# Kernel optimization log

Hardware: AMD Instinct MI355X
Metric: run time of the kernel (lower is better)

Reference implementation:

```python
"""One post-norm (DeepNorm) layer of a bidirectional hybrid encoder trunk.

The layer has a single mixer sub-layer with two parallel token-mixer branches.
Both branches read the same normalised residual stream through ONE combined
input projection whose columns are partitioned among:
  * branch A: multi-head latent attention (DeepSeek-V3 style: low-rank query,
    low-rank compressed KV, decoupled shared rotary key), dense and
    bidirectional, swept in 128-query blocks;
  * branch B: dilated sliding-window attention (LongNet-style mixture of
    dilations). Three head groups use (window, dilation) = (128,1), (512,4),
    (2048,16). Each query attends to itself and to keys gathered by stride at
    distances d, 2d, ... up to window/2 on each side. The groups' outputs are
    combined per position by their softmax denominators. T5 relative-position
    bias (32 log-spaced buckets per head, one table shared by all layers) is
    added to these logits;
  * a SiLU gate path per branch (Mamba-block-style widening);
  * a per-channel sigmoid merge gate per branch (Griffin-style merge).
Each branch is projected to D_MODEL, the branches are merged by their sigmoid
gates, and one output projection follows. Residual update:
  x <- LayerNorm(alpha * x + sublayer(x)),  alpha = (2*DEPTH)^(1/4).

Inputs:  x (BATCH, SEQ, D_MODEL) float32 plus parameters (see setup_inputs).
Output:  (BATCH, SEQ, D_MODEL).
"""
import math
import jax, jax.numpy as jnp
from jax import lax
import numpy as np

D_MODEL = 4096
BATCH = 1
SEQ = 8192
DEPTH = 1

MLA_HEADS = 16
Q_LORA_RANK = 1024
KV_LORA_RANK = 512
QK_NOPE_DIM = 128
QK_ROPE_DIM = 64
QK_HEAD_DIM = QK_NOPE_DIM + QK_ROPE_DIM
V_HEAD_DIM = 128
MLA_WIDTH = MLA_HEADS * V_HEAD_DIM
ROPE_THETA = 10000.0
Q_BLOCK = 128

DIL_GROUPS = ((128, 1), (512, 4), (2048, 16))
N_DIL_GROUPS = 3
DSWA_HEADS_PER_GROUP = 8
DSWA_HEADS = N_DIL_GROUPS * DSWA_HEADS_PER_GROUP
DSWA_HEAD_DIM = 128
DSWA_QKV_WIDTH = DSWA_HEADS * DSWA_HEAD_DIM
DSWA_WIDTH = DSWA_HEADS_PER_GROUP * DSWA_HEAD_DIM

REL_BUCKETS = 32
REL_MAX_DISTANCE = 1024

DEEPNORM_ALPHA = (2.0 * DEPTH) ** 0.25
DEEPNORM_BETA = (8.0 * DEPTH) ** -0.25
LN_EPS = 1e-5
RMS_EPS = 1e-6
NEG_INF = -1e30

IN_SPLITS = (
    Q_LORA_RANK,
    KV_LORA_RANK + QK_ROPE_DIM,
    DSWA_QKV_WIDTH,
    DSWA_QKV_WIDTH,
    DSWA_QKV_WIDTH,
    MLA_WIDTH,
    DSWA_WIDTH,
    D_MODEL,
    D_MODEL,
)
IN_WIDTH = sum(IN_SPLITS)
IN_OFFSETS = tuple(int(v) for v in np.cumsum(IN_SPLITS)[:-1])
DSWA_V_START = IN_OFFSETS[3]
DSWA_V_END = IN_OFFSETS[4]


def layer_norm(x, g, b):
    xf = x.astype(jnp.float32)
    mu = jnp.mean(xf, axis=-1, keepdims=True)
    xc = xf - mu
    var = jnp.mean(xc * xc, axis=-1, keepdims=True)
    return (xc * lax.rsqrt(var + LN_EPS) * g.astype(jnp.float32) + b.astype(jnp.float32)).astype(x.dtype)


def rms_norm(x, g):
    xf = x.astype(jnp.float32)
    y = xf * lax.rsqrt(jnp.mean(xf * xf, axis=-1, keepdims=True) + RMS_EPS)
    return (y * g.astype(jnp.float32)).astype(x.dtype)


def rope(t, cos, sin):
    half = t.shape[-1] // 2
    t1 = t[..., :half].astype(jnp.float32)
    t2 = t[..., half:].astype(jnp.float32)
    return jnp.concatenate([t1 * cos - t2 * sin, t2 * cos + t1 * sin], axis=-1).astype(t.dtype)


def t5_bucket(rel):
    nb = REL_BUCKETS // 2
    max_exact = nb // 2
    n = jnp.abs(rel)
    nf = jnp.maximum(n, 1).astype(jnp.float32)
    large = max_exact + (jnp.log(nf / max_exact) / math.log(REL_MAX_DISTANCE / max_exact)
                         * (nb - max_exact)).astype(jnp.int32)
    large = jnp.minimum(large, nb - 1)
    return jnp.where(rel > 0, nb, 0) + jnp.where(n < max_exact, n, large)


def mla_attention(q_a, kv_a, q_a_norm_g, w_q_b, kv_a_norm_g, w_kv_b):
    B, S, _ = q_a.shape
    q = (rms_norm(q_a, q_a_norm_g) @ w_q_b).reshape(B, S, MLA_HEADS, QK_HEAD_DIM)
    q_nope, q_pe = q[..., :QK_NOPE_DIM], q[..., QK_NOPE_DIM:]
    c_kv, k_pe = kv_a[..., :KV_LORA_RANK], kv_a[..., KV_LORA_RANK:]
    kv = (rms_norm(c_kv, kv_a_norm_g) @ w_kv_b).reshape(B, S, MLA_HEADS, QK_NOPE_DIM + V_HEAD_DIM)
    k_nope, v = kv[..., :QK_NOPE_DIM], kv[..., QK_NOPE_DIM:]

    pos = jnp.arange(S, dtype=jnp.float32)
    inv_freq = 1.0 / (ROPE_THETA ** (jnp.arange(0, QK_ROPE_DIM, 2, dtype=jnp.float32) / QK_ROPE_DIM))
    ang = pos[:, None] * inv_freq[None, :]
    cos, sin = jnp.cos(ang), jnp.sin(ang)
    q_pe = rope(q_pe, cos[None, :, None, :], sin[None, :, None, :])
    k_pe = rope(k_pe, cos[None], sin[None])

    scale = QK_HEAD_DIM ** -0.5
    n_blk = S // Q_BLOCK

    def to_blocks(t):
        return jnp.moveaxis(t.reshape(B, n_blk, Q_BLOCK, t.shape[2], t.shape[3]), 1, 0)

    def attend(blk):
        qn_b, qp_b = blk
        s = (jnp.einsum('bqhd,bkhd->bhqk', qn_b, k_nope)
             + jnp.einsum('bqhd,bkd->bhqk', qp_b, k_pe)).astype(jnp.float32) * scale
        p = jax.nn.softmax(s, axis=-1)
        return jnp.einsum('bhqk,bkhd->bqhd', p.astype(v.dtype), v)

    o = lax.map(attend, (to_blocks(q_nope), to_blocks(q_pe)))
    return jnp.moveaxis(o, 0, 1).reshape(B, S, MLA_WIDTH)


def dilated_band_attention(q, k, v, bias_tab, window, dil):
    B, S, H, Dh = q.shape
    half = window // (2 * dil)
    L = -(-S // (half * dil)) * half
    nb = L // half
    Sp = L * dil
    pad = ((0, 0), (0, Sp - S), (0, 0), (0, 0))

    def to_res(t):
        return jnp.pad(t, pad).reshape(B, L, dil, H, Dh).transpose(0, 2, 1, 3, 4)

    def band(t):
        widths = [(0, 0), (0, 0), (half, half)] + [(0, 0)] * (t.ndim - 3)
        tb = jnp.pad(t, widths).reshape(t.shape[:2] + (nb + 2, half) + t.shape[3:])
        return jnp.concatenate([tb[:, :, :-2], tb[:, :, 1:-1], tb[:, :, 2:]], axis=3)

    qr = to_res(q).reshape(B, dil, nb, half, H, Dh)
    kb = band(to_res(k))
    vb = band(to_res(v))
    valid = (jnp.arange(Sp) < S).reshape(L, dil).T[None]
    kvalid = band(valid)

    steps = jnp.arange(3 * half)[None, :] - half - jnp.arange(half)[:, None]
    in_band = jnp.abs(steps) <= half
    bias = jnp.transpose(bias_tab[t5_bucket(steps * dil)], (2, 0, 1)).astype(jnp.float32)

    s = jnp.einsum('brnqhd,brnkhd->brnhqk', qr, kb).astype(jnp.float32) * (Dh ** -0.5) + bias
    mask = in_band & kvalid[:, :, :, None, None, :]
    s = jnp.where(mask, s, NEG_INF)
    m = jnp.max(s, axis=-1, keepdims=True)
    p = jnp.exp(s - m)
    den = jnp.sum(p, axis=-1, keepdims=True)
    o = jnp.einsum('brnhqk,brnkhd->brnqhd', (p / den).astype(v.dtype), vb)
    lse = (m + jnp.log(den))[..., 0]

    o = o.reshape(B, dil, L, H, Dh).transpose(0, 2, 1, 3, 4).reshape(B, Sp, H, Dh)[:, :S]
    lse = lse.transpose(0, 1, 2, 4, 3).reshape(B, dil, L, H).transpose(0, 2, 1, 3).reshape(B, Sp, H)[:, :S]
    return o, lse


def dilated_mixture(dq, dk, dv, rel_bias):
    B, S, _ = dq.shape
    q = dq.reshape(B, S, DSWA_HEADS, DSWA_HEAD_DIM)
    k = dk.reshape(B, S, DSWA_HEADS, DSWA_HEAD_DIM)
    v = dv.reshape(B, S, DSWA_HEADS, DSWA_HEAD_DIM)
    outs, lses = [], []
    for g, (window, dil) in enumerate(DIL_GROUPS):
        hs = slice(g * DSWA_HEADS_PER_GROUP, (g + 1) * DSWA_HEADS_PER_GROUP)
        o, lse = dilated_band_attention(q[:, :, hs], k[:, :, hs], v[:, :, hs], rel_bias[:, hs], window, dil)
        outs.append(o)
        lses.append(lse)
    w = jax.nn.softmax(jnp.stack(lses, axis=0), axis=0)
    mix = jnp.sum(w[..., None] * jnp.stack(outs, axis=0).astype(jnp.float32), axis=0)
    return mix.astype(dq.dtype).reshape(B, S, DSWA_WIDTH)


def setup_inputs(seed: int = 0) -> dict:
    key = jax.random.key(seed)
    ks = jax.random.split(key, 16)
    f32 = jnp.float32
    x = jax.random.normal(ks[0], (BATCH, SEQ, D_MODEL), f32)
    emb_ln_g = 1.0 + 0.02 * jax.random.normal(ks[1], (D_MODEL,), f32)
    emb_ln_b = 0.02 * jax.random.normal(ks[2], (D_MODEL,), f32)
    rel_bias = 0.5 * jax.random.normal(ks[3], (REL_BUCKETS, DSWA_HEADS), f32)
    col_scale = jnp.ones((IN_WIDTH,), f32).at[DSWA_V_START:DSWA_V_END].set(DEEPNORM_BETA)
    w_in = jax.random.normal(ks[4], (DEPTH, D_MODEL, IN_WIDTH), f32) * (D_MODEL ** -0.5) * col_scale
    q_a_norm_g = 1.0 + 0.02 * jax.random.normal(ks[5], (DEPTH, Q_LORA_RANK), f32)
    w_q_b = jax.random.normal(ks[6], (DEPTH, Q_LORA_RANK, MLA_HEADS * QK_HEAD_DIM), f32) * (Q_LORA_RANK ** -0.5)
    kv_a_norm_g = 1.0 + 0.02 * jax.random.normal(ks[7], (DEPTH, KV_LORA_RANK), f32)
    kv_col_scale = jnp.tile(jnp.concatenate([jnp.ones((QK_NOPE_DIM,), f32),
                                             jnp.full((V_HEAD_DIM,), DEEPNORM_BETA, f32)]), MLA_HEADS)
    w_kv_b = (jax.random.normal(ks[8], (DEPTH, KV_LORA_RANK, MLA_HEADS * (QK_NOPE_DIM + V_HEAD_DIM)), f32)
              * (KV_LORA_RANK ** -0.5) * kv_col_scale)
    w_o_mla = jax.random.normal(ks[9], (DEPTH, MLA_WIDTH, D_MODEL), f32) * (MLA_WIDTH ** -0.5) * DEEPNORM_BETA
    w_o_dswa = jax.random.normal(ks[10], (DEPTH, DSWA_WIDTH, D_MODEL), f32) * (DSWA_WIDTH ** -0.5) * DEEPNORM_BETA
    w_out = jax.random.normal(ks[11], (DEPTH, D_MODEL, D_MODEL), f32) * (D_MODEL ** -0.5) * DEEPNORM_BETA
    ln_g = 1.0 + 0.02 * jax.random.normal(ks[12], (DEPTH, D_MODEL), f32)
    ln_b = 0.02 * jax.random.normal(ks[13], (DEPTH, D_MODEL), f32)
    return {"x": x, "emb_ln_g": emb_ln_g, "emb_ln_b": emb_ln_b, "rel_bias": rel_bias,
            "w_in": w_in, "q_a_norm_g": q_a_norm_g, "w_q_b": w_q_b, "kv_a_norm_g": kv_a_norm_g,
            "w_kv_b": w_kv_b, "w_o_mla": w_o_mla, "w_o_dswa": w_o_dswa, "w_out": w_out,
            "ln_g": ln_g, "ln_b": ln_b}


def reference(x, emb_ln_g, emb_ln_b, rel_bias, w_in, q_a_norm_g, w_q_b, kv_a_norm_g,
              w_kv_b, w_o_mla, w_o_dswa, w_out, ln_g, ln_b):
    h = layer_norm(x, emb_ln_g, emb_ln_b)
    for l in range(DEPTH):
        proj = h @ w_in[l]
        q_a, kv_a, dq, dk, dv, g_mla, g_dswa, r_mla, r_dswa = jnp.split(proj, IN_OFFSETS, axis=-1)
        a = mla_attention(q_a, kv_a, q_a_norm_g[l], w_q_b[l], kv_a_norm_g[l], w_kv_b[l])
        y_mla = (a * jax.nn.silu(g_mla)) @ w_o_mla[l]
        b = dilated_mixture(dq, dk, dv, rel_bias)
        y_dswa = (b * jax.nn.silu(g_dswa)) @ w_o_dswa[l]
        merged = jax.nn.sigmoid(r_mla) * y_mla + jax.nn.sigmoid(r_dswa) * y_dswa
        out = merged @ w_out[l]
        h = layer_norm(DEEPNORM_ALPHA * h + out, ln_g[l], ln_b[l])
    return h
```

## Files before the change

### kernel.hip

```cpp
#include <hip/hip_runtime.h>
#include <hip/hip_cooperative_groups.h>
#include <cstdio>
#include <cstdint>
#include <cmath>
namespace cg = cooperative_groups;

constexpr int SEQ = 8192, DM = 4096;
constexpr int LDP = 22272;
constexpr int C_QA = 0, C_CKV = 1024, C_DQ = 1536, C_DK = 4608, C_DV = 7680, C_GMLA = 10752, C_GDSWA = 12800, C_RMLA = 13824, C_RDSWA = 17920, C_KPE = 22016;
constexpr int IN_W = 22080;
constexpr float LOG2E = 1.4426950408889634f;
constexpr float QS_D = 0.08838834764831845f * LOG2E;
constexpr float QS_M = 0.07216878364870323f * LOG2E;
constexpr float ALPHA = 1.189207115002721f;
constexpr float LN_EPS = 1e-5f, RMS_EPS = 1e-6f;
constexpr float Q8_SC = 64.f, K8_SC = 16.f;
constexpr float A_SC = 256.f, B_SC = 128.f, T_SC = 512.f, W_OM_SC = 1024.f, W_OD_SC = 1024.f, W_OUT_SC = 2048.f;

__device__ __forceinline__ int opaque_tid() { int t = threadIdx.x; asm volatile("" : "+v"(t)); return t; }

namespace pg8 {
#define PG8_LAS __attribute__((address_space(3)))
typedef unsigned short bf16_t;
typedef short bf16x8 __attribute__((ext_vector_type(8)));
typedef float f32x4 __attribute__((ext_vector_type(4)));
typedef unsigned u32x4 __attribute__((ext_vector_type(4)));
constexpr int BM = 256, BK = 64, HALF = 128, HTB = HALF * BK * 2  , STAGE_BYTES = 8 * HTB, NXCD = 8, WGM = 8;

__host__ __device__ __forceinline__ int lds_byte(int r, int c) { const int st = (r >> 4) * 2 + (c >> 5), rr = r & 15, cc = c & 31, ob = rr * 64 + cc * 2; return st * 1024 + (ob ^ (((ob >> 9) & 1) << 5)); }
__host__ __device__ __forceinline__ void stage_rc(int b, int& R, int& C) { const int st = b / 1024, sb = b % 1024, swz = sb ^ (((sb >> 9) & 1) << 5); R = (st >> 1) * 16 + swz / 64; C = (st & 1) * 32 + (swz % 64) / 2; }
__host__ __device__ __forceinline__ int perm32(int rho) { const int n = rho >> 4, i = rho & 15; return 8 * (i >> 2) + 4 * n + (i & 3); }

struct Unit { int pm, pn; };
struct Gemm { const bf16_t* A; const bf16_t* Bt; int M, N, K, lda, ldb; };

struct StaticOrder {
    int nM, nN, nwg, G, c;
    __host__ __device__ void init(int M, int N, int G_, int c_) { nM = M / BM; nN = N / BM; nwg = nM * nN; G = G_; c = c_; }
    __host__ __device__ bool next(int i, Unit& u) const {
        const long L = (long)i * G + c; if (L >= nwg) return false;
        int wgid = (int)L; { const int q = nwg / NXCD, r = nwg % NXCD, xcd = wgid % NXCD, off = wgid / NXCD; wgid = (xcd < r ? xcd * (q + 1) : r * (q + 1) + (xcd - r) * q) + off; }
        const int nig = WGM * nN, gid = wgid / nig, fm = gid * WGM, gsz = (nM - fm) < WGM ? (nM - fm) : WGM;
        u.pm = fm + ((wgid % nig) % gsz); u.pn = (wgid % nig) / gsz; return true;
    }
    __device__ __forceinline__ void a_ready(const Unit&) const {}
    __device__ __forceinline__ void done(const Unit&) const {}
};


// ... 45 lines not shown
        else if (pn < 54) body<1>(acc, u, wr, wc, fr, fq, osc, nullptr);
        else if (pn < 86) body<2>(acc, u, wr, wc, fr, fq, osc, nullptr);
        else if (wc < 2) {
            const int row0 = u.pm * BM + wr * 64 + fr, c0 = wc * 32 + 8 * fq;
#pragma unroll
            for (int ai = 0; ai < 2; ++ai)
#pragma unroll
                for (int m = 0; m < 4; ++m) { const int row = row0 + ai * HALF + m * 16; f32x4 v0 = acc[ai][0][m][0] * osc, v1 = acc[ai][0][m][1] * osc;
                    const f32x4* cs = (const f32x4*)(rope + (size_t)row * 64 + c0); rope8(v0, v1, cs[0], cs[1]);
                    v0 = v0 * K8_SC; v1 = v1 * K8_SC; const i32x2 w8 = {cvt4_fp8(v0[0], v0[1], v0[2], v0[3]), cvt4_fp8(v1[0], v1[1], v1[2], v1[3])};
#pragma unroll
                    for (int hh = 0; hh < 16; ++hh) *(i32x2*)((unsigned char*)kpe + ((size_t)hh * SEQ + row) * 256 + 128 + c0) = w8; }
        }
    }
};
struct EpiQ {
    static constexpr bool PERM = true, AFTER_DRAIN = false;
    bf16_t* q; const float* rss; const float* rope;
    __device__ __forceinline__ void operator()(const f32x4 (&acc)[2][2][4][2], const Unit& u, int wr, int wc, int fr, int fq) const {
        const int row0 = u.pm * BM + wr * 64 + fr, col0 = u.pn * BM + wc * 32 + 8 * fq;
        const int cw0 = col0 % 192, cw1 = (col0 + HALF) % 192;
#pragma unroll
        for (int ai = 0; ai < 2; ++ai)
#pragma unroll
            for (int m = 0; m < 4; ++m) { const int row = row0 + ai * HALF + m * 16; const float sc = QS_M / sqrtf(rss[row] * (1.f / 1024.f) + RMS_EPS);
#pragma unroll
                for (int bj = 0; bj < 2; ++bj) { f32x4 v0 = acc[ai][bj][m][0] * sc, v1 = acc[ai][bj][m][1] * sc; const int cw = bj ? cw1 : cw0;
                    if (cw >= 128) { const f32x4* cs = (const f32x4*)(rope + (size_t)row * 64 + (cw - 128)); rope8(v0, v1, cs[0], cs[1]); }
                    v0 = v0 * Q8_SC; v1 = v1 * Q8_SC; *(i32x2*)((unsigned char*)q + (size_t)row * 3072 + col0 + bj * HALF) = (i32x2){cvt4_fp8(v0[0], v0[1], v0[2], v0[3]), cvt4_fp8(v1[0], v1[1], v1[2], v1[3])}; } }
    }
};
struct EpiKV {
    static constexpr bool PERM = true, AFTER_DRAIN = false;
    bf16_t* kv; const float* rss; unsigned char* k8;
    __device__ __forceinline__ void operator()(const f32x4 (&acc)[2][2][4][2], const Unit& u, int wr, int wc, int fr, int fq) const {
        const int row0 = u.pm * BM + wr * 64 + fr, col0 = u.pn * BM + wc * 32 + 8 * fq;
#pragma unroll
        for (int ai = 0; ai < 2; ++ai)
#pragma unroll
            for (int m = 0; m < 4; ++m) { const int row = row0 + ai * HALF + m * 16; const float sc = 1.f / sqrtf(rss[row] * (1.f / 512.f) + RMS_EPS);
                { const f32x4 k0v = acc[ai][0][m][0] * (sc * K8_SC), k1v = acc[ai][0][m][1] * (sc * K8_SC);
                  *(i32x2*)(k8 + ((size_t)u.pn * SEQ + row) * 256 + wc * 32 + 8 * fq) = (i32x2){cvt4_fp8(k0v[0], k0v[1], k0v[2], k0v[3]), cvt4_fp8(k1v[0], k1v[1], k1v[2], k1v[3])}; }
                *(u32x4*)(kv + (size_t)row * 4096 + col0 + HALF) = pack8(acc[ai][1][m][0] * sc, acc[ai][1][m][1] * sc); }
    }
};
template <int PASS> struct EpiY {
    static constexpr bool PERM = true, AFTER_DRAIN = false;
    bf16_t* T; const bf16_t* gate; unsigned char* T8;
    __device__ __forceinline__ void operator()(const f32x4 (&acc)[2][2][4][2], const Unit& u, int wr, int wc, int fr, int fq) const {
        const int row0 = u.pm * BM + wr * 64 + fr, col0 = u.pn * BM + wc * 32 + 8 * fq;
        constexpr float osc = PASS == 0 ? 1.f / (A_SC * W_OM_SC) : 1.f / (B_SC * W_OD_SC), tsc = T_SC;
#pragma unroll
        for (int ai = 0; ai < 2; ++ai)
#pragma unroll
            for (int m = 0; m < 4; ++m) { const int row = row0 + ai * HALF + m * 16;
#pragma unroll
                for (int bj = 0; bj < 2; ++bj) { const u32x4 gw = *(const u32x4*)(gate + (size_t)row * LDP + col0 + bj * HALF); bf16_t* tp = T + (size_t)row * 4096 + col0 + bj * HALF;
                    f32x4 v0 = acc[ai][bj][m][0] * osc, v1 = acc[ai][bj][m][1] * osc;
                    v0 = v0 * (f32x4){bflo(gw.x), bfhi(gw.x), bflo(gw.y), bfhi(gw.y)}; v1 = v1 * (f32x4){bflo(gw.z), bfhi(gw.z), bflo(gw.w), bfhi(gw.w)};
                    if (PASS == 0) { *(u32x4*)tp = pack8(v0, v1); }
                    else { const u32x4 tw = *(const u32x4*)tp; v0 = (v0 + (f32x4){bflo(tw.x), bfhi(tw.x), bflo(tw.y), bfhi(tw.y)}) * tsc; v1 = (v1 + (f32x4){bflo(tw.z), bfhi(tw.z), bflo(tw.w), bfhi(tw.w)}) * tsc;
                        *(i32x2*)(T8 + (size_t)row * 4096 + col0 + bj * HALF) = (i32x2){cvt4_fp8(v0[0], v0[1], v0[2], v0[3]), cvt4_fp8(v1[0], v1[1], v1[2], v1[3])}; } } }
    }
};
struct EpiOut {
    static constexpr bool PERM = false, AFTER_DRAIN = false;
    const float* x; const float* stats; const float* g; const float* b; float* out; float osc;
    __device__ __forceinline__ void operator()(const f32x4 (&acc)[2][2][4][2], const Unit& u, int wr, int wc, int fr, int fq) const {
        const int row0 = u.pm * BM + wr * 64 + fr, col0 = u.pn * BM + wc * 32 + 4 * fq;
#pragma unroll
        for (int bj = 0; bj < 2; ++bj)
#pragma unroll
            for (int n = 0; n < 2; ++n) { const int col = col0 + bj * HALF + n * 16; const f32x4 gv = *(const f32x4*)(g + col) * ALPHA, bv = *(const f32x4*)(b + col) * ALPHA;
#pragma unroll
                for (int ai = 0; ai < 2; ++ai)
#pragma unroll
// ... 178 lines not shown
#define PK4(P, BASE, OUT) do { unsigned a0 = cvtpk(P[BASE + 0], P[BASE + 1]), a1 = cvtpk(P[BASE + 2], P[BASE + 3]);   \
    unsigned b0 = cvtpk(P[BASE + 4], P[BASE + 5]), b1 = cvtpk(P[BASE + 6], P[BASE + 7]);                              \
    auto r0 = __builtin_amdgcn_permlane32_swap(a0, b0, false, false); auto r1 = __builtin_amdgcn_permlane32_swap(a1, b1, false, false); \
    u32x4 w = {r0[0], r1[0], r0[1], r1[1]}; OUT = *reinterpret_cast<bf16x8*>(&w); } while (0)
  PK4(p0, 0, pa0); PK4(p0, 8, pa1); PK4(p1, 0, pa2); PK4(p1, 8, pa3);
#undef PK4
}
template <int NPE>
__device__ __forceinline__ void qkt(f32x16& p0, f32x16& p1, const char* Kn, const char* Kp, const bf16x8* qr, const char* qpe, int r32, int hi) {
  p0 = f32x16{}; p1 = f32x16{};
#pragma unroll
  for (int d0 = 0; d0 < 8; ++d0) { const int cb = (d0 * 16 + hi * 8) * 2;
    bf16x8 b0 = *reinterpret_cast<const bf16x8*>(Kn + KSWZ(r32, cb));
    bf16x8 b1 = *reinterpret_cast<const bf16x8*>(Kn + KSWZ(32 + r32, cb));
    p0 = __builtin_amdgcn_mfma_f32_32x32x16_bf16(b0, qr[d0], p0, 0, 0, 0);
    p1 = __builtin_amdgcn_mfma_f32_32x32x16_bf16(b1, qr[d0], p1, 0, 0, 0); }
#pragma unroll
  for (int d0 = 0; d0 < NPE; ++d0) { const int cb = (d0 * 16 + hi * 8) * 2;
    bf16x8 b0 = *reinterpret_cast<const bf16x8*>(Kp + KPSWZ(r32, cb));
    bf16x8 b1 = *reinterpret_cast<const bf16x8*>(Kp + KPSWZ(32 + r32, cb));
    p0 = __builtin_amdgcn_mfma_f32_32x32x16_bf16(b0, qr[8 + d0], p0, 0, 0, 0);
    p1 = __builtin_amdgcn_mfma_f32_32x32x16_bf16(b1, qr[8 + d0], p1, 0, 0, 0); }
}
typedef int i32x8 __attribute__((ext_vector_type(8))); typedef int i32x4 __attribute__((ext_vector_type(4)));
__device__ __forceinline__ void qkt8(f32x16& p0, f32x16& p1, const char* K8t, const i32x8* q8, int r32, int hi) {
  p0 = f32x16{}; p1 = f32x16{};
#pragma unroll
  for (int s = 0; s < 3; ++s) { const int cb = 64 * s + 32 * hi;
    const i32x4 a0 = *reinterpret_cast<const i32x4*>(K8t + KSWZ(r32, cb)), a1 = *reinterpret_cast<const i32x4*>(K8t + KSWZ(r32, cb + 16));
    const i32x4 c0 = *reinterpret_cast<const i32x4*>(K8t + KSWZ(32 + r32, cb)), c1 = *reinterpret_cast<const i32x4*>(K8t + KSWZ(32 + r32, cb + 16));
    p0 = __builtin_amdgcn_mfma_scale_f32_32x32x64_f8f6f4(__builtin_shufflevector(a0, a1, 0, 1, 2, 3, 4, 5, 6, 7), q8[s], p0, 0, 0, 0, 0, 0, 0);
    p1 = __builtin_amdgcn_mfma_scale_f32_32x32x64_f8f6f4(__builtin_shufflevector(c0, c1, 0, 1, 2, 3, 4, 5, 6, 7), q8[s], p1, 0, 0, 0, 0, 0, 0); }
}
__device__ __forceinline__ int v_st(int k, int c) { const int kk = (k & ~0xC) | ((k & 4) << 1) | ((k & 8) >> 1); return ((kk >> 3) * 4 + (c >> 5)) * 512 + ((kk & 7) * 32 + (c & 31)) * 2; }
__device__ __forceinline__ int v_rd_base(int lane) { return ((lane & 3) << 3) | (((lane >> 2) & 3) << 6) | (((lane >> 4) & 1) << 5) | (((lane >> 5) & 1) << 8); }
constexpr int v_rd_off(int d0, int ks, int half) { return d0 * 512 + ks * 4096 + half * 2048; }
template <int OFF> __device__ __forceinline__ s16x4 tr_read(int vb) {
  s16x4 r; asm volatile("ds_read_b64_tr_b16 %0, %1 offset:%2" : "=&v"(r) : "v"(vb), "i"(OFF) : "memory"); return r;
}
template <int D0> __device__ __forceinline__ void pv_one(f32x16& od, int vb, bf16x8 pa0, bf16x8 pa1, bf16x8 pa2, bf16x8 pa3) {
  const s16x4 l0 = tr_read<v_rd_off(D0, 0, 0)>(vb), h0 = tr_read<v_rd_off(D0, 0, 1)>(vb), l1 = tr_read<v_rd_off(D0, 1, 0)>(vb), h1 = tr_read<v_rd_off(D0, 1, 1)>(vb);
  const s16x4 l2 = tr_read<v_rd_off(D0, 2, 0)>(vb), h2 = tr_read<v_rd_off(D0, 2, 1)>(vb), l3 = tr_read<v_rd_off(D0, 3, 0)>(vb), h3 = tr_read<v_rd_off(D0, 3, 1)>(vb);
  asm volatile("s_waitcnt lgkmcnt(0)" ::: "memory"); SBAR();
#define PK(L, H) (bf16x8){L[0], L[1], L[2], L[3], H[0], H[1], H[2], H[3]}
  od = __builtin_amdgcn_mfma_f32_32x32x16_bf16(pa0, PK(l0, h0), od, 0, 0, 0);
  od = __builtin_amdgcn_mfma_f32_32x32x16_bf16(pa1, PK(l1, h1), od, 0, 0, 0);
  od = __builtin_amdgcn_mfma_f32_32x32x16_bf16(pa2, PK(l2, h2), od, 0, 0, 0);
  od = __builtin_amdgcn_mfma_f32_32x32x16_bf16(pa3, PK(l3, h3), od, 0, 0, 0);
#undef PK
}
__device__ __forceinline__ void pv_d0(f32x16* o, int vb, bf16x8 pa0, bf16x8 pa1, bf16x8 pa2, bf16x8 pa3) {
  pv_one<0>(o[0], vb, pa0, pa1, pa2, pa3); pv_one<1>(o[1], vb, pa0, pa1, pa2, pa3); pv_one<2>(o[2], vb, pa0, pa1, pa2, pa3); pv_one<3>(o[3], vb, pa0, pa1, pa2, pa3);
}
#define RESC(a) do { if (__any((a) < 1.f)) { if (hi == 0) al_l[r32] = (a); asm volatile("s_waitcnt lgkmcnt(0)" ::: "memory"); \
    _Pragma("unroll") for (int d = 0; d < 4; ++d) _Pragma("unroll") for (int r = 0; r < 16; ++r) o[d][r] *= al_l[crow(r, hi)]; } } while (0)

#define LAS3 __attribute__((address_space(3)))
__device__ __forceinline__ void mla_unit(const bf16_t* __restrict__ Qb, const bf16_t* __restrict__ Kh, const bf16_t* __restrict__ Vh, const bf16_t* __restrict__ Kpe,
                                         const bf16_t* __restrict__ Gb, bf16_t* __restrict__ Ob, char* lds, LAS3 unsigned char* ldsl) {
  constexpr int LDQ = 3072, LDK = 4096, LDO = 2048, NT = SEQ / KVBLK; constexpr float QKC = 1.f / (Q8_SC * K8_SC);
  constexpr int STG = 32768, O_V = 0, O_KN = 16384, M_WS = 3 * STG;
  const int tid = opaque_tid(), wid = __builtin_amdgcn_readfirstlane(tid >> 6), lane = tid & 63, r32 = lane & 31, hi = lane >> 5;
  float* ws = (float*)(lds + M_WS) + wid * 64; float* li_l = ws; float* al_l = ws + 32;
  float m_reg = -1e30f, l_reg = 0; f32x16 o[4] = {}; i32x8 q8[3];
  { const unsigned char* Qw = (const unsigned char*)Qb + (long)(wid * QBLK + r32) * LDQ + hi * 32;
#pragma unroll
    for (int s = 0; s < 3; ++s) { const i32x4 a = *reinterpret_cast<const i32x4*>(Qw + 64 * s), b = *reinterpret_cast<const i32x4*>(Qw + 64 * s + 16); q8[s] = __builtin_shufflevector(a, b, 0, 1, 2, 3, 4, 5, 6, 7); } }
  asm volatile("s_waitcnt vmcnt(0)" ::: "memory"); SBAR();
  int vsrc[2], ksrc[2];
#pragma unroll
  for (int i = 0; i < 2; ++i) { const int c = wid + 8 * i;
    { const int sub = c * 2 + (lane >> 5), kk = (sub >> 2) * 8 + ((lane & 31) >> 2), k = (kk & ~0xC) | ((kk & 4) << 1) | ((kk & 8) >> 1); vsrc[i] = k * LDK + (sub & 3) * 32 + (lane & 3) * 8; }
    { const int row = c * 4 + (lane >> 4), colB = ((lane & 15) * 16) ^ ((row & 15) << 4); ksrc[i] = row * 256 + colB; } }
#define DMA16(gptr, ldsoff) __builtin_amdgcn_global_load_lds((const unsigned*)(gptr), (LAS3 unsigned*)(ldsl + (ldsoff)), 16, 0, 0)
#define ISSUE_K(t, s) do { const unsigned char* kb_ = (const unsigned char*)Kh + (long)(t) * (KVBLK * 256); DMA16(kb_ + ksrc[0], (s) * STG + O_KN + wid * 1024); DMA16(kb_ + ksrc[1], (s) * STG + O_KN + (wid + 8) * 1024); } while (0)
#define ISSUE_V(t, s) do { const bf16_t* vb_ = Vh + (long)(t) * (KVBLK * LDK); DMA16(vb_ + vsrc[0], (s) * STG + O_V + wid * 1024); DMA16(vb_ + vsrc[1], (s) * STG + O_V + (wid + 8) * 1024); } while (0)
#define WAITBAR(N) do { asm volatile("s_waitcnt vmcnt(" #N ") lgkmcnt(0)" ::: "memory"); __builtin_amdgcn_s_barrier(); asm volatile("" ::: "memory"); } while (0)
  const int vb0 = (int)(uintptr_t)lds + O_V + v_rd_base(lane);
  f32x16 pA0, pA1, pB0, pB1; float alA, alB; bf16x8 pa0, pa1, pa2, pa3;
  int s0 = 0, s1 = 1, s2 = 2;
#define ROT() do { const int t_ = s0; s0 = s1; s1 = s2; s2 = t_; } while (0)
  ISSUE_K(0, 0); ISSUE_V(0, 0); ISSUE_K(1, 1);
  WAITBAR(2);
  ISSUE_K(2, s2); ISSUE_V(1, s1);
  qkt8(pA0, pA1, lds + s0 * STG + O_KN, q8, r32, hi); partialSM<11>(pA0, pA1, m_reg, alA, QKC);
  WAITBAR(4); ROT();
#define STEP(PX0, PX1, ALX, PY0, PY1, ALY, j_) do { const bool ik_ = (j_) + 2 < NT, iv_ = (j_) + 1 < NT; \
    if (ik_) ISSUE_K((j_) + 2, s2); if (iv_) ISSUE_V((j_) + 1, s1); \
    SBAR(); qkt8(PX0, PX1, lds + s0 * STG + O_KN, q8, r32, hi); \
    finishSM(PY0, PY1, ALY, l_reg, pa0, pa1, pa2, pa3); SBAR(); \
    pv_d0(o, vb0 + s2 * STG, pa0, pa1, pa2, pa3); partialSM<11>(PX0, PX1, m_reg, ALX, QKC); \
    RESC(ALX); \
    if (ik_) WAITBAR(4); else WAITBAR(0); ROT(); } while (0)
  for (int j = 1; j + 1 < NT; j += 2) {
    STEP(pB0, pB1, alB, pA0, pA1, alA, j);
    STEP(pA0, pA1, alA, pB0, pB1, alB, j + 1);
  }
  STEP(pB0, pB1, alB, pA0, pA1, alA, NT - 1);
  finishSM(pB0, pB1, alB, l_reg, pa0, pa1, pa2, pa3); SBAR();
  pv_d0(o, vb0 + s2 * STG, pa0, pa1, pa2, pa3);
  if (hi == 0) li_l[r32] = l_reg; asm volatile("s_waitcnt lgkmcnt(0)" ::: "memory");
  float rli[16];
#pragma unroll
  for (int r = 0; r < 16; ++r) rli[r] = __builtin_amdgcn_rcpf(li_l[crow(r, hi)]);
  __syncthreads();
  const bf16_t* Gw = Gb + (long)(wid * QBLK) * LDP;
  { bf16_t* stg = (bf16_t*)(lds + wid * 8704);
#pragma unroll
    for (int r = 0; r < 16; ++r) { const int orow = crow(r, hi);
#pragma unroll
      for (int d0 = 0; d0 < 4; ++d0) { const float ov = o[d0][r] * rli[r]; stg[orow * 136 + d0 * 32 + r32] = (bf16_t)(cvtpk(ov, ov) & 0xffffu); } }
    asm volatile("s_waitcnt lgkmcnt(0)" ::: "memory");
    int lz = lane; asm volatile("" : "+v"(lz));
#pragma unroll
    for (int i = 0; i < 8; ++i) { const int id = i * 64 + lz, row = id >> 4, c = (id & 15) * 8;
      const u32x4 ov = *(const u32x4*)(stg + row * 136 + c); const u32x4 gv = *(const u32x4*)(Gw + (long)row * LDP + c);
#define PLO(k) (__uint_as_float(ov[k] << 16) * __uint_as_float(gv[k] << 16) * A_SC)
#define PHI(k) (__uint_as_float(ov[k] & 0xffff0000u) * __uint_as_float(gv[k] & 0xffff0000u) * A_SC)
      typedef int i32x2 __attribute__((ext_vector_type(2)));
      *(i32x2*)((unsigned char*)Ob + (long)(wid * QBLK + row) * LDO + c) = (i32x2){pg8::cvt4_fp8(PLO(0), PHI(0), PLO(1), PHI(1)), pg8::cvt4_fp8(PLO(2), PHI(2), PLO(3), PHI(3))}; } }
#undef PLO
#undef PHI
  __syncthreads();
#undef DMA16
#undef ISSUE_K
#undef ISSUE_V
#undef WAITBAR
#undef ROT
#undef STEP
}

__device__ __forceinline__ void dswa_unit(int H, int rs, int qb, const bf16_t* __restrict__ proj, const float* __restrict__ bias2, bf16_t* __restrict__ Od, float* __restrict__ lse, char* lds) {
  const int g = H >> 3, dil = 1 << (2 * g), L = SEQ / dil, Q0 = qb * 256, T0 = Q0 - 64;
  const int tid = opaque_tid(), wid = tid >> 6, lane = tid & 63, r32 = lane & 31, hi = lane >> 5;
  char* V_lds = lds + OFF_V; char* Kn_lds = lds + OFF_KN;
  float* ws = (float*)(lds + OFF_WS) + wid * 64; float* li_l = ws; float* al_l = ws + 32;
  float* bl = (float*)(lds + OFF_BIAS);
// ... 153 lines not shown
            for (int j = 0; j < 16; ++j) { v[j] = xr[64 * j]; s += (v[j].x + v[j].y) + (v[j].z + v[j].w); }
            const float mean = wave_sum(s) * (1.f / DM); float s2 = 0.f;
#pragma unroll
            for (int j = 0; j < 16; ++j) { v[j] = v[j] - mean; s2 += (v[j].x * v[j].x + v[j].y * v[j].y) + (v[j].z * v[j].z + v[j].w * v[j].w); }
            const float rstd = 1.f / sqrtf(wave_sum(s2) * (1.f / DM) + LN_EPS);
            if (lane == 0) { stats[2 * m] = mean; stats[2 * m + 1] = rstd; }
            int* o4 = (int*)((unsigned char*)Hb + (size_t)m * DM) + lane;
#pragma unroll
            for (int j = 0; j < 16; ++j) { const f32x4 gv = ((const f32x4*)emb_g)[64 * j + lane], bv = ((const f32x4*)emb_b)[64 * j + lane]; const f32x4 y = (v[j] * rstd * gv + bv) * H_SC;
                int d = __builtin_amdgcn_cvt_pk_fp8_f32(y.x, y.y, 0, false); d = __builtin_amdgcn_cvt_pk_fp8_f32(y.z, y.w, d, true); o4[64 * j] = d; }
        }
        for (int e = gt; e < SEQ * 32; e += NGT) { const int pos = e >> 5, i = e & 31; const float invf = 1.0f / powf(10000.0f, (float)(2 * i) / 64.0f); const float ang = (float)pos * invf;
            double t = (double)ang * 0.15915494309189535; t -= __builtin_floor(t); const float tf = (float)t;
            rope[2 * e] = __builtin_amdgcn_cosf(tf); rope[2 * e + 1] = __builtin_amdgcn_sinf(tf); }
        for (int e = gt; e < 3 * 8 * 129; e += NGT) { const int j = e % 129 - 64, hh = (e / 129) % 8, g = e / (129 * 8), dil = 1 << (2 * g); const int rel = j * dil, n = rel < 0 ? -rel : rel;
            int bk; if (n < 8) bk = n; else { const float nf = (float)n; int lg = 8 + (int)(logf(nf / 8.f) / 4.852030263919617f * 8.f); bk = lg < 15 ? lg : 15; }
            if (rel > 0) bk += 16;
            bias2[e] = rel_bias[bk * 24 + g * 8 + hh] * LOG2E; }
        for (int e = gt; e < 2 * SEQ; e += NGT) rss_q[e] = 0.f;
    }
    grid.sync();

    for (int rep = 0; rep < REP1; ++rep) {
        pg8::Gemm g{Hb, Win_t, SEQ, LDP, 2048, 2048, 2048}; pg8::StaticOrder S; S.init(SEQ, LDP, G, bx);
        pg8::EpiProj E{proj, Kpe, rep ? nullptr : rss_q, rep ? nullptr : rss_kv, rope, 1.f / (H_SC * W_SC)};
        pg8::gemm_phase<pg8::EpiProj, pg8::StaticOrder, true, true, true>(ldsl, g, S, E);
    }
    grid.sync();

    for (int rep = 0; rep < REP2; ++rep) {
        { pg8::Gemm g{proj + C_QA, Wqb_t, SEQ, 3072, 1024, LDP, 1024}; pg8::StaticOrder S; S.init(SEQ, 3072, G, bx);
          pg8::EpiQ E{Qmla, rss_q, rope}; pg8::gemm_phase<pg8::EpiQ, pg8::StaticOrder, true, true>(ldsl, g, S, E); }
        { pg8::Gemm g{proj + C_CKV, Wkvb_t, SEQ, 4096, 512, LDP, 512}; pg8::StaticOrder S; S.init(SEQ, 4096, G, bx);
          pg8::EpiKV E{KVmla, rss_kv, (unsigned char*)Kpe}; pg8::gemm_phase<pg8::EpiKV, pg8::StaticOrder, true, true>(ldsl, g, S, E); }
        __syncthreads();
        for (int u = vcu; u < 768; u += G) { const int H = u >> 5, rem = u & 31, g = H >> 3, nqb = 32 >> (2 * g); att::dswa_unit(H, rem / nqb, rem % nqb, proj, bias2, Odswa, lse, (char*)lds); }
    }
    grid.sync();

    for (int rep = 0; rep < REP3; ++rep) {
        for (int u = vcu; u < 512; u += G) { const int h = u >> 5, qb = u & 31; const size_t r0 = (size_t)qb * 256;
            att::mla_unit((const bf16*)((const unsigned char*)Qmla + r0 * 3072 + h * 192), (const bf16*)((const unsigned char*)Kpe + (size_t)h * SEQ * 256), KVmla + h * 256 + 128, Kpe, proj + r0 * LDP + C_GMLA + h * 128, (bf16*)((unsigned char*)Amla + r0 * 2048 + h * 128), (char*)lds, ldsl); }
        PHASE_IDS();
        for (int it = gt; it < SEQ * 128; it += NGT) { const int pos = it >> 7, c8 = it & 127, hh = c8 >> 4, col = c8 * 8;
            const float l0 = lse[((size_t)0 * SEQ + pos) * 8 + hh], l1 = lse[((size_t)1 * SEQ + pos) * 8 + hh], l2 = lse[((size_t)2 * SEQ + pos) * 8 + hh];
            const float mx = fmaxf(l0, fmaxf(l1, l2)); float e0 = __builtin_amdgcn_exp2f(l0 - mx), e1 = __builtin_amdgcn_exp2f(l1 - mx), e2 = __builtin_amdgcn_exp2f(l2 - mx);
            const float inv = 1.f / (e0 + e1 + e2); e0 *= inv; e1 *= inv; e2 *= inv;
            const v4u a0 = *(const v4u*)(Odswa + ((size_t)0 * SEQ + pos) * 1024 + col), a1 = *(const v4u*)(Odswa + ((size_t)1 * SEQ + pos) * 1024 + col), a2 = *(const v4u*)(Odswa + ((size_t)2 * SEQ + pos) * 1024 + col);
            const v4u gg = *(const v4u*)(proj + (size_t)pos * LDP + C_GDSWA + col);
#define MLO(k) ((pg8::bflo(a0[k]) * e0 + pg8::bflo(a1[k]) * e1 + pg8::bflo(a2[k]) * e2) * pg8::bflo(gg[k]) * B_SC)
#define MHI(k) ((pg8::bfhi(a0[k]) * e0 + pg8::bfhi(a1[k]) * e1 + pg8::bfhi(a2[k]) * e2) * pg8::bfhi(gg[k]) * B_SC)
            *(pg8::i32x2*)((unsigned char*)Bdswa + (size_t)pos * 1024 + col) = (pg8::i32x2){pg8::cvt4_fp8(MLO(0), MHI(0), MLO(1), MHI(1)), pg8::cvt4_fp8(MLO(2), MHI(2), MLO(3), MHI(3))}; }
#undef MLO
#undef MHI
    }
    grid.sync();

    for (int rep = 0; rep < REP4; ++rep) {
        { pg8::Gemm g{Amla, Womla_t, SEQ, 4096, 1024, 1024, 1024}; pg8::StaticOrder S; S.init(SEQ, 4096, G, bx);
          pg8::EpiY<0> E{Tm, proj + C_RMLA, T8}; pg8::gemm_phase<pg8::EpiY<0>, pg8::StaticOrder, true, true, true>(ldsl, g, S, E); }
        { pg8::Gemm g{Bdswa, Wodswa_t, SEQ, 4096, 512, 512, 512}; pg8::StaticOrder S; S.init(SEQ, 4096, G, bx);
          pg8::EpiY<1> E{Tm, proj + C_RDSWA, T8}; pg8::gemm_phase<pg8::EpiY<1>, pg8::StaticOrder, true, true, true>(ldsl, g, S, E); }
    }
    grid.sync();

    for (int rep = 0; rep < REP5; ++rep) {
        pg8::Gemm g{(const bf16*)T8, Wout_t, SEQ, 4096, 2048, 2048, 2048}; pg8::StaticOrder S; S.init(SEQ, 4096, G, bx);
        pg8::EpiOut E{x, stats, emb_g, emb_b, a.out, 1.f / (T_SC * W_OUT_SC)}; pg8::gemm_phase<pg8::EpiOut, pg8::StaticOrder, true, true, true>(ldsl, g, S, E);
    }
    grid.sync();

    { PHASE_IDS();
    for (int m = gw; m < SEQ; m += NGW) {
        f32x4* xr = (f32x4*)(a.out + (size_t)m * DM) + lane;
        f32x4 v[16]; float s = 0.f;
// ... 31 lines not shown
```

Before: 1.959 ms.

## Store MLA V as transposed FP8 and run PV with FP8 scaled MFMA

The KV up-projection epilogue now quantizes V to FP8 with a scale and writes it transposed and permuted into a per-head [dim][seq] layout, replacing the bf16 row-major V. The MLA attention loop loads this smaller V tile (one DMA per wave instead of two, with a smaller LDS stage) and computes P·V with fp8 32x32x64 MFMAs after converting probabilities to FP8. The aim is to halve V bandwidth and LDS traffic and raise PV MFMA throughput. The costs are lower precision for P and V, and byte-granular scattered stores in the epilogue.

```diff
diff --git a/kernel.hip b/kernel.hip
--- a/kernel.hip
+++ b/kernel.hip
@@ -14,7 +14,7 @@
 constexpr float QS_M = 0.07216878364870323f * LOG2E;
 constexpr float ALPHA = 1.189207115002721f;
 constexpr float LN_EPS = 1e-5f, RMS_EPS = 1e-6f;
-constexpr float Q8_SC = 64.f, K8_SC = 16.f;
+constexpr float Q8_SC = 64.f, K8_SC = 16.f, V8_SC = 64.f;
 constexpr float A_SC = 256.f, B_SC = 128.f, T_SC = 512.f, W_OM_SC = 1024.f, W_OD_SC = 1024.f, W_OUT_SC = 2048.f;
 
 __device__ __forceinline__ int opaque_tid() { int t = threadIdx.x; asm volatile("" : "+v"(t)); return t; }
@@ -126,16 +126,21 @@
 };
 struct EpiKV {
     static constexpr bool PERM = true, AFTER_DRAIN = false;
-    bf16_t* kv; const float* rss; unsigned char* k8;
+    unsigned char* vt8; const float* rss; unsigned char* k8;
     __device__ __forceinline__ void operator()(const f32x4 (&acc)[2][2][4][2], const Unit& u, int wr, int wc, int fr, int fq) const {
-        const int row0 = u.pm * BM + wr * 64 + fr, col0 = u.pn * BM + wc * 32 + 8 * fq;
+        const int row0 = u.pm * BM + wr * 64 + fr, dl = wc * 32 + 8 * fq;
 #pragma unroll
         for (int ai = 0; ai < 2; ++ai)
 #pragma unroll
             for (int m = 0; m < 4; ++m) { const int row = row0 + ai * HALF + m * 16; const float sc = 1.f / sqrtf(rss[row] * (1.f / 512.f) + RMS_EPS);
                 { const f32x4 k0v = acc[ai][0][m][0] * (sc * K8_SC), k1v = acc[ai][0][m][1] * (sc * K8_SC);
-                  *(i32x2*)(k8 + ((size_t)u.pn * SEQ + row) * 256 + wc * 32 + 8 * fq) = (i32x2){cvt4_fp8(k0v[0], k0v[1], k0v[2], k0v[3]), cvt4_fp8(k1v[0], k1v[1], k1v[2], k1v[3])}; }
-                *(u32x4*)(kv + (size_t)row * 4096 + col0 + HALF) = pack8(acc[ai][1][m][0] * sc, acc[ai][1][m][1] * sc); }
+                  *(i32x2*)(k8 + ((size_t)u.pn * SEQ + row) * 256 + dl) = (i32x2){cvt4_fp8(k0v[0], k0v[1], k0v[2], k0v[3]), cvt4_fp8(k1v[0], k1v[1], k1v[2], k1v[3])}; }
+                const f32x4 v0 = acc[ai][1][m][0] * (sc * V8_SC), v1 = acc[ai][1][m][1] * (sc * V8_SC);
+                const unsigned w0 = (unsigned)cvt4_fp8(v0[0], v0[1], v0[2], v0[3]), w1 = (unsigned)cvt4_fp8(v1[0], v1[1], v1[2], v1[3]);
+                const int kt = m * 16 + fr, kk = kt & 31, pi = ((kk >> 2) & 1) * 32 + (kk & 3) + 4 * (kk >> 3) + 16 * (kt >> 5);
+                unsigned char* vp = vt8 + ((size_t)u.pn * 128 + dl) * SEQ + (row & ~63) + pi;
+#pragma unroll
+                for (int e2 = 0; e2 < 4; ++e2) { vp[(size_t)e2 * SEQ] = (unsigned char)(w0 >> (8 * e2)); vp[(size_t)(4 + e2) * SEQ] = (unsigned char)(w1 >> (8 * e2)); } }
     }
 };
 template <int PASS> struct EpiY {
@@ -380,6 +385,27 @@
     p0 = __builtin_amdgcn_mfma_scale_f32_32x32x64_f8f6f4(__builtin_shufflevector(a0, a1, 0, 1, 2, 3, 4, 5, 6, 7), q8[s], p0, 0, 0, 0, 0, 0, 0);
     p1 = __builtin_amdgcn_mfma_scale_f32_32x32x64_f8f6f4(__builtin_shufflevector(c0, c1, 0, 1, 2, 3, 4, 5, 6, 7), q8[s], p1, 0, 0, 0, 0, 0, 0); }
 }
+__device__ __forceinline__ int cvt4nc(float a, float b, float c, float d) { const int r = __builtin_amdgcn_cvt_pk_fp8_f32(a, b, 0, false); return __builtin_amdgcn_cvt_pk_fp8_f32(c, d, r, true); }
+__device__ __forceinline__ void finishSM8(f32x16& p0, f32x16& p1, float alpha, float& l_reg, i32x8& pa) {
+#pragma unroll
+  for (int r = 0; r < 16; ++r) p1[r] = __builtin_amdgcn_exp2f(p1[r]);
+  float ps = 0;
+#pragma unroll
+  for (int r = 0; r < 16; ++r) ps += p0[r];
+#pragma unroll
+  for (int r = 0; r < 16; ++r) ps += p1[r];
+  { auto rr = __builtin_amdgcn_permlane32_swap(__float_as_uint(ps), __float_as_uint(ps), false, false);
+    ps = __uint_as_float(rr[0]) + __uint_as_float(rr[1]); }
+  l_reg = l_reg * alpha + ps;
+#pragma unroll
+  for (int i = 0; i < 4; ++i) { pa[i] = cvt4nc(p0[4 * i], p0[4 * i + 1], p0[4 * i + 2], p0[4 * i + 3]); pa[4 + i] = cvt4nc(p1[4 * i], p1[4 * i + 1], p1[4 * i + 2], p1[4 * i + 3]); }
+}
+__device__ __forceinline__ void pv8(f32x16* o, const char* VT, const i32x8 pa, int r32, int hi) {
+  const int f = (r32 >> 2) & 3; const char* b = VT + r32 * 64; const int c0 = ((2 * hi) ^ f) * 16, c1 = ((2 * hi + 1) ^ f) * 16;
+#pragma unroll
+  for (int d0 = 0; d0 < 4; ++d0) { const i32x4 x = *reinterpret_cast<const i32x4*>(b + d0 * 2048 + c0), y = *reinterpret_cast<const i32x4*>(b + d0 * 2048 + c1);
+    o[d0] = __builtin_amdgcn_mfma_scale_f32_32x32x64_f8f6f4(pa, __builtin_shufflevector(x, y, 0, 1, 2, 3, 4, 5, 6, 7), o[d0], 0, 0, 0, 0, 0, 0); }
+}
 __device__ __forceinline__ int v_st(int k, int c) { const int kk = (k & ~0xC) | ((k & 4) << 1) | ((k & 8) >> 1); return ((kk >> 3) * 4 + (c >> 5)) * 512 + ((kk & 7) * 32 + (c & 31)) * 2; }
 __device__ __forceinline__ int v_rd_base(int lane) { return ((lane & 3) << 3) | (((lane >> 2) & 3) << 6) | (((lane >> 4) & 1) << 5) | (((lane >> 5) & 1) << 8); }
 constexpr int v_rd_off(int d0, int ks, int half) { return d0 * 512 + ks * 4096 + half * 2048; }
@@ -407,7 +433,7 @@
 __device__ __forceinline__ void mla_unit(const bf16_t* __restrict__ Qb, const bf16_t* __restrict__ Kh, const bf16_t* __restrict__ Vh, const bf16_t* __restrict__ Kpe,
                                          const bf16_t* __restrict__ Gb, bf16_t* __restrict__ Ob, char* lds, LAS3 unsigned char* ldsl) {
   constexpr int LDQ = 3072, LDK = 4096, LDO = 2048, NT = SEQ / KVBLK; constexpr float QKC = 1.f / (Q8_SC * K8_SC);
-  constexpr int STG = 32768, O_V = 0, O_KN = 16384, M_WS = 3 * STG;
+  constexpr int STG = 24576, O_V = 0, O_KN = 8192, M_WS = 3 * STG;
   const int tid = opaque_tid(), wid = __builtin_amdgcn_readfirstlane(tid >> 6), lane = tid & 63, r32 = lane & 31, hi = lane >> 5;
   float* ws = (float*)(lds + M_WS) + wid * 64; float* li_l = ws; float* al_l = ws + 32;
   float m_reg = -1e30f, l_reg = 0; f32x16 o[4] = {}; i32x8 q8[3];
@@ -415,42 +441,41 @@
 #pragma unroll
     for (int s = 0; s < 3; ++s) { const i32x4 a = *reinterpret_cast<const i32x4*>(Qw + 64 * s), b = *reinterpret_cast<const i32x4*>(Qw + 64 * s + 16); q8[s] = __builtin_shufflevector(a, b, 0, 1, 2, 3, 4, 5, 6, 7); } }
   asm volatile("s_waitcnt vmcnt(0)" ::: "memory"); SBAR();
-  int vsrc[2], ksrc[2];
+  int vsrc, ksrc[2];
 #pragma unroll
   for (int i = 0; i < 2; ++i) { const int c = wid + 8 * i;
-    { const int sub = c * 2 + (lane >> 5), kk = (sub >> 2) * 8 + ((lane & 31) >> 2), k = (kk & ~0xC) | ((kk & 4) << 1) | ((kk & 8) >> 1); vsrc[i] = k * LDK + (sub & 3) * 32 + (lane & 3) * 8; }
     { const int row = c * 4 + (lane >> 4), colB = ((lane & 15) * 16) ^ ((row & 15) << 4); ksrc[i] = row * 256 + colB; } }
+  { const int row = wid * 16 + (lane >> 2), ch = (lane & 3) ^ ((row >> 2) & 3); vsrc = row * SEQ + ch * 16; }
 #define DMA16(gptr, ldsoff) __builtin_amdgcn_global_load_lds((const unsigned*)(gptr), (LAS3 unsigned*)(ldsl + (ldsoff)), 16, 0, 0)
 #define ISSUE_K(t, s) do { const unsigned char* kb_ = (const unsigned char*)Kh + (long)(t) * (KVBLK * 256); DMA16(kb_ + ksrc[0], (s) * STG + O_KN + wid * 1024); DMA16(kb_ + ksrc[1], (s) * STG + O_KN + (wid + 8) * 1024); } while (0)
-#define ISSUE_V(t, s) do { const bf16_t* vb_ = Vh + (long)(t) * (KVBLK * LDK); DMA16(vb_ + vsrc[0], (s) * STG + O_V + wid * 1024); DMA16(vb_ + vsrc[1], (s) * STG + O_V + (wid + 8) * 1024); } while (0)
+#define ISSUE_V(t, s) do { DMA16((const unsigned char*)Vh + (long)(t) * KVBLK + vsrc, (s) * STG + O_V + wid * 1024); } while (0)
 #define WAITBAR(N) do { asm volatile("s_waitcnt vmcnt(" #N ") lgkmcnt(0)" ::: "memory"); __builtin_amdgcn_s_barrier(); asm volatile("" ::: "memory"); } while (0)
-  const int vb0 = (int)(uintptr_t)lds + O_V + v_rd_base(lane);
-  f32x16 pA0, pA1, pB0, pB1; float alA, alB; bf16x8 pa0, pa1, pa2, pa3;
+  f32x16 pA0, pA1, pB0, pB1; float alA, alB; i32x8 pa;
   int s0 = 0, s1 = 1, s2 = 2;
 #define ROT() do { const int t_ = s0; s0 = s1; s1 = s2; s2 = t_; } while (0)
   ISSUE_K(0, 0); ISSUE_V(0, 0); ISSUE_K(1, 1);
   WAITBAR(2);
   ISSUE_K(2, s2); ISSUE_V(1, s1);
-  qkt8(pA0, pA1, lds + s0 * STG + O_KN, q8, r32, hi); partialSM<11>(pA0, pA1, m_reg, alA, QKC);
-  WAITBAR(4); ROT();
+  qkt8(pA0, pA1, lds + s0 * STG + O_KN, q8, r32, hi); partialSM<8>(pA0, pA1, m_reg, alA, QKC);
+  WAITBAR(3); ROT();
 #define STEP(PX0, PX1, ALX, PY0, PY1, ALY, j_) do { const bool ik_ = (j_) + 2 < NT, iv_ = (j_) + 1 < NT; \
     if (ik_) ISSUE_K((j_) + 2, s2); if (iv_) ISSUE_V((j_) + 1, s1); \
     SBAR(); qkt8(PX0, PX1, lds + s0 * STG + O_KN, q8, r32, hi); \
-    finishSM(PY0, PY1, ALY, l_reg, pa0, pa1, pa2, pa3); SBAR(); \
-    pv_d0(o, vb0 + s2 * STG, pa0, pa1, pa2, pa3); partialSM<11>(PX0, PX1, m_reg, ALX, QKC); \
+    finishSM8(PY0, PY1, ALY, l_reg, pa); SBAR(); \
+    pv8(o, lds + s2 * STG + O_V, pa, r32, hi); partialSM<8>(PX0, PX1, m_reg, ALX, QKC); \
     RESC(ALX); \
-    if (ik_) WAITBAR(4); else WAITBAR(0); ROT(); } while (0)
+    if (ik_) WAITBAR(3); else WAITBAR(0); ROT(); } while (0)
   for (int j = 1; j + 1 < NT; j += 2) {
     STEP(pB0, pB1, alB, pA0, pA1, alA, j);
     STEP(pA0, pA1, alA, pB0, pB1, alB, j + 1);
   }
   STEP(pB0, pB1, alB, pA0, pA1, alA, NT - 1);
-  finishSM(pB0, pB1, alB, l_reg, pa0, pa1, pa2, pa3); SBAR();
-  pv_d0(o, vb0 + s2 * STG, pa0, pa1, pa2, pa3);
+  finishSM8(pB0, pB1, alB, l_reg, pa); SBAR();
+  pv8(o, lds + s2 * STG + O_V, pa, r32, hi);
   if (hi == 0) li_l[r32] = l_reg; asm volatile("s_waitcnt lgkmcnt(0)" ::: "memory");
   float rli[16];
 #pragma unroll
-  for (int r = 0; r < 16; ++r) rli[r] = __builtin_amdgcn_rcpf(li_l[crow(r, hi)]);
+  for (int r = 0; r < 16; ++r) rli[r] = __builtin_amdgcn_rcpf(li_l[crow(r, hi)]) * (1.f / V8_SC);
   __syncthreads();
   const bf16_t* Gw = Gb + (long)(wid * QBLK) * LDP;
   { bf16_t* stg = (bf16_t*)(lds + wid * 8704);
@@ -670,7 +695,7 @@
         { pg8::Gemm g{proj + C_QA, Wqb_t, SEQ, 3072, 1024, LDP, 1024}; pg8::StaticOrder S; S.init(SEQ, 3072, G, bx);
           pg8::EpiQ E{Qmla, rss_q, rope}; pg8::gemm_phase<pg8::EpiQ, pg8::StaticOrder, true, true>(ldsl, g, S, E); }
         { pg8::Gemm g{proj + C_CKV, Wkvb_t, SEQ, 4096, 512, LDP, 512}; pg8::StaticOrder S; S.init(SEQ, 4096, G, bx);
-          pg8::EpiKV E{KVmla, rss_kv, (unsigned char*)Kpe}; pg8::gemm_phase<pg8::EpiKV, pg8::StaticOrder, true, true>(ldsl, g, S, E); }
+          pg8::EpiKV E{(unsigned char*)KVmla  , rss_kv, (unsigned char*)Kpe}; pg8::gemm_phase<pg8::EpiKV, pg8::StaticOrder, true, true>(ldsl, g, S, E); }
         __syncthreads();
         for (int u = vcu; u < 768; u += G) { const int H = u >> 5, rem = u & 31, g = H >> 3, nqb = 32 >> (2 * g); att::dswa_unit(H, rem / nqb, rem % nqb, proj, bias2, Odswa, lse, (char*)lds); }
     }
@@ -678,7 +703,7 @@
 
     for (int rep = 0; rep < REP3; ++rep) {
         for (int u = vcu; u < 512; u += G) { const int h = u >> 5, qb = u & 31; const size_t r0 = (size_t)qb * 256;
-            att::mla_unit((const bf16*)((const unsigned char*)Qmla + r0 * 3072 + h * 192), (const bf16*)((const unsigned char*)Kpe + (size_t)h * SEQ * 256), KVmla + h * 256 + 128, Kpe, proj + r0 * LDP + C_GMLA + h * 128, (bf16*)((unsigned char*)Amla + r0 * 2048 + h * 128), (char*)lds, ldsl); }
+            att::mla_unit((const bf16*)((const unsigned char*)Qmla + r0 * 3072 + h * 192), (const bf16*)((const unsigned char*)Kpe + (size_t)h * SEQ * 256), (const bf16*)((const unsigned char*)KVmla + (size_t)h * 128 * SEQ), Kpe, proj + r0 * LDP + C_GMLA + h * 128, (bf16*)((unsigned char*)Amla + r0 * 2048 + h * 128), (char*)lds, ldsl); }
         PHASE_IDS();
         for (int it = gt; it < SEQ * 128; it += NGT) { const int pos = it >> 7, c8 = it & 127, hh = c8 >> 4, col = c8 * 8;
             const float l0 = lse[((size_t)0 * SEQ + pos) * 8 + hh], l1 = lse[((size_t)1 * SEQ + pos) * 8 + hh], l2 = lse[((size_t)2 * SEQ + pos) * 8 + hh];
```

New measurement: 1.837 ms. 6.2% less time.
